# Kernel optimization log

Measured on AMD Instinct MI355X. Metric: run time of the kernel, lower is better.

The kernel has to match this reference:

```python
import math
import jax, jax.numpy as jnp
from jax import lax

D_MODEL = 1024
BATCH = 8
SEQ = 2048
DEPTH = 4
DEC_BATCH = 128
DEC_SEQ = 8
PAST_LEN = 8192

N_MIXERS = 3
N_ATTN_LAYERS = (DEPTH + 2) // 3
N_SSM_LAYERS = (DEPTH + 1) // 3
N_POOL_LAYERS = DEPTH // 3

HEAD_DIM = 64
N_HEADS = D_MODEL // HEAD_DIM
N_KV_HEADS = 4
GQA_GROUP = N_HEADS // N_KV_HEADS
WINDOW = 128
BLOCK_Q = 128
Q_DIM = N_HEADS * HEAD_DIM
KV_DIM = N_KV_HEADS * HEAD_DIM
QKV_DIM = Q_DIM + 2 * KV_DIM
REL_BUCKETS = 32
REL_MAX_DIST = 128

D_INNER = 2 * D_MODEL
SSM_HEAD_DIM = 64
SSM_HEADS = D_INNER // SSM_HEAD_DIM
SSM_GROUPS = 4
SSM_HEADS_PER_GROUP = SSM_HEADS // SSM_GROUPS
D_STATE = 128
CONV_WIDTH = 4
CONV_DIM = D_INNER + 2 * SSM_GROUPS * D_STATE
SSM_IN_DIM = D_INNER + CONV_DIM + SSM_HEADS
SSD_CHUNK = 128
RMS_EPS = 1e-5

POOL_WINDOWS = (2, 4, 8, 16)
POOL_GROUPS = len(POOL_WINDOWS)
POOL_GROUP_DIM = D_MODEL // POOL_GROUPS
POOL_STATE_LEN = max(POOL_WINDOWS) - 1

D_FF = -(-8 * D_MODEL // (3 * 256)) * 256

DEEPNORM_ALPHA = (2 * DEPTH) ** 0.25
DEEPNORM_BETA = (8 * DEPTH) ** -0.25
LN_EPS = 1e-5


def _layer_norm(x, g, b):
    xf = x.astype(jnp.float32)
    mu = xf.mean(-1, keepdims=True)
    var = jnp.square(xf - mu).mean(-1, keepdims=True)
    return (xf - mu) * lax.rsqrt(var + LN_EPS) * g + b


def _swiglu(x, wg, wu, wd):
    return (jax.nn.silu(x @ wg) * (x @ wu)) @ wd


def _t5_bucket(dist):
    n = jnp.maximum(dist, 0)
    max_exact = REL_BUCKETS // 2
    nf = jnp.maximum(n, 1).astype(jnp.float32)
    large = max_exact + (jnp.log(nf / max_exact) / math.log(REL_MAX_DIST / max_exact)
                         * (REL_BUCKETS - max_exact)).astype(jnp.int32)
    large = jnp.minimum(large, REL_BUCKETS - 1)
    return jnp.where(n < max_exact, n, large)


def _qkv(x, w_qkv, b_qkv):
    h = x @ w_qkv + b_qkv
    lead = x.shape[:-1]
    q = h[..., :Q_DIM].reshape(*lead, N_KV_HEADS, GQA_GROUP, HEAD_DIM)
    k = h[..., Q_DIM:Q_DIM + KV_DIM].reshape(*lead, N_KV_HEADS, HEAD_DIM)
    v = h[..., Q_DIM + KV_DIM:].reshape(*lead, N_KV_HEADS, HEAD_DIM)
    return q, k, v


def _sink_attention(q, k, v, dist, valid, rel_bias, sinks):
    s = jnp.einsum('...qkgd,...skd->...kgqs', q, k).astype(jnp.float32) * (HEAD_DIM ** -0.5)
    bias = rel_bias.astype(jnp.float32)[_t5_bucket(dist)]
    bias = jnp.moveaxis(bias, -1, 0).reshape(N_KV_HEADS, GQA_GROUP, *dist.shape)
    s = jnp.where(valid, s + bias, -jnp.inf)
    sink = sinks.astype(jnp.float32).reshape(N_KV_HEADS, GQA_GROUP, 1, 1)
    m = jnp.maximum(s.max(-1, keepdims=True), sink)
    p = jnp.exp(s - m)
    w = p / (p.sum(-1, keepdims=True) + jnp.exp(sink - m))
    return jnp.einsum('...kgqs,...skd->...qkgd', w, v.astype(jnp.float32))


def _swa_prompt(x, w_qkv, b_qkv, w_o, b_o, sinks, rel_bias):
    b, l, _ = x.shape
    nb = l // BLOCK_Q
    q, k, v = _qkv(x, w_qkv, b_qkv)
    qb = q.reshape(b, nb, BLOCK_Q, N_KV_HEADS, GQA_GROUP, HEAD_DIM)

    def band(t):
        tb = t.reshape(b, nb, BLOCK_Q, N_KV_HEADS, HEAD_DIM)
        prev = jnp.concatenate([jnp.zeros_like(tb[:, :1]), tb[:, :-1]], axis=1)
        return jnp.concatenate([prev, tb], axis=2)

    qi = jnp.arange(BLOCK_Q, dtype=jnp.int32)
    si = jnp.arange(2 * BLOCK_Q, dtype=jnp.int32)
    dist = qi[:, None] + BLOCK_Q - si[None, :]
    kpos = jnp.arange(nb, dtype=jnp.int32)[:, None] * BLOCK_Q + si[None, :] - BLOCK_Q
    valid = (dist >= 0) & (dist < WINDOW) & (kpos[:, None, :] >= 0)
    o = _sink_attention(qb, band(k), band(v), dist, valid[:, None, None], rel_bias, sinks)
    y = o.reshape(b, l, Q_DIM) @ w_o + b_o
    return y, k[:, -WINDOW:], v[:, -WINDOW:]


def _swa_sample(x, k_buf, v_buf, start, w_qkv, b_qkv, w_o, b_o, sinks, rel_bias):
    b, l, _ = x.shape
    q, k, v = _qkv(x, w_qkv, b_qkv)
    k_all = jnp.concatenate([k_buf.astype(k.dtype), k], axis=1)
    v_all = jnp.concatenate([v_buf.astype(v.dtype), v], axis=1)
    qpos = start + jnp.arange(l, dtype=jnp.int32)
    kpos = start - WINDOW + jnp.arange(WINDOW + l, dtype=jnp.int32)
    dist = qpos[:, None] - kpos[None, :]
    valid = (dist >= 0) & (dist < WINDOW)
    o = _sink_attention(q, k_all, v_all, dist, valid, rel_bias, sinks)
    y = o.reshape(b, l, Q_DIM) @ w_o + b_o
    return y, k_all[:, -WINDOW:], v_all[:, -WINDOW:]


def _ssd_scan(x, dt, a, bm, cm, h0, chunk):
    b, l = x.shape[:2]
    nc = l // chunk

    def to_chunks(t):
        return jnp.moveaxis(t.astype(jnp.float32).reshape(b, nc, chunk, *t.shape[2:]), 1, 0)

    causal = jnp.tril(jnp.ones((chunk, chunk), dtype=bool))[None, :, :, None, None]

    def step(h, inp):
        xc, dtc, bc, cc = inp
        acum = jnp.cumsum(dtc * a, axis=1)
        seg = acum[:, :, None] - acum[:, None, :]
        lmat = jnp.exp(jnp.where(causal, seg, -jnp.inf))
        cb = jnp.einsum('btgn,bsgn->btsg', cc, bc)
        w = cb[..., None] * lmat * dtc[:, None]
        y = jnp.einsum('btsgr,bsgrp->btgrp', w, xc)
        y = y + jnp.einsum('btgn,bgrpn->btgrp', cc, h) * jnp.exp(acum)[..., None]
        decay = jnp.exp(acum[:, -1:] - acum) * dtc
        h = h * jnp.exp(acum[:, -1])[..., None, None] + jnp.einsum('bsgn,bsgrp->bgrpn', bc, decay[..., None] * xc)
        return h, y

    h, ys = lax.scan(step, h0, (to_chunks(x), to_chunks(dt), to_chunks(bm), to_chunks(cm)))
    return jnp.moveaxis(ys, 0, 1).reshape(x.shape), h


def _mamba2(x, conv_state, ssm_state, w_in, conv_w, conv_b, dt_bias, a_log, d_skip, norm_w, w_out):
    b, l, _ = x.shape
    zxbcdt = x @ w_in
    z = zxbcdt[..., :D_INNER]
    xbc = zxbcdt[..., D_INNER:D_INNER + CONV_DIM]
    dt = zxbcdt[..., D_INNER + CONV_DIM:]
    xpad = jnp.concatenate([conv_state.astype(xbc.dtype), xbc], axis=1)
    conv = conv_b + sum(xpad[:, j:j + l] * conv_w[j] for j in range(CONV_WIDTH))
    xbc = jax.nn.silu(conv)
    gbn = SSM_GROUPS * D_STATE
    xs = xbc[..., :D_INNER].reshape(b, l, SSM_GROUPS, SSM_HEADS_PER_GROUP, SSM_HEAD_DIM)
    bm = xbc[..., D_INNER:D_INNER + gbn].reshape(b, l, SSM_GROUPS, D_STATE)
    cm = xbc[..., D_INNER + gbn:].reshape(b, l, SSM_GROUPS, D_STATE)
    dt = jax.nn.softplus(dt.astype(jnp.float32) + dt_bias).reshape(b, l, SSM_GROUPS, SSM_HEADS_PER_GROUP)
    a = -jnp.exp(a_log.astype(jnp.float32)).reshape(SSM_GROUPS, SSM_HEADS_PER_GROUP)
    h0 = ssm_state.astype(jnp.float32).reshape(b, SSM_GROUPS, SSM_HEADS_PER_GROUP, SSM_HEAD_DIM, D_STATE)
    y, h = _ssd_scan(xs, dt, a, bm, cm, h0, min(SSD_CHUNK, l))
    y = y + d_skip.reshape(SSM_GROUPS, SSM_HEADS_PER_GROUP, 1) * xs
    y = y.reshape(b, l, D_INNER) * jax.nn.silu(z.astype(jnp.float32))
    yg = y.reshape(b, l, SSM_GROUPS, D_INNER // SSM_GROUPS)
    yg = yg * lax.rsqrt(jnp.mean(yg * yg, -1, keepdims=True) + RMS_EPS)
    y = yg.reshape(b, l, D_INNER) * norm_w
    new_h = h.reshape(b, SSM_HEADS, SSM_HEAD_DIM, D_STATE)
    return y @ w_out, xpad[:, -(CONV_WIDTH - 1):], new_h


def _pool_mixer(x, prefix, start, pool_w, pool_scale):
    b, l, _ = x.shape
    xf = x.astype(jnp.float32)
    xp = jnp.concatenate([prefix.astype(jnp.float32), xf], axis=1)
    cs = jnp.concatenate([jnp.zeros((b, 1, D_MODEL), jnp.float32), jnp.cumsum(xp, axis=1)], axis=1)
    hi = cs[:, POOL_STATE_LEN + 1:]
    pos = start + jnp.arange(l, dtype=jnp.int32)
    outs = []
    for g, w in enumerate(POOL_WINDOWS):
        sl = slice(g * POOL_GROUP_DIM, (g + 1) * POOL_GROUP_DIM)
        lo = cs[:, POOL_STATE_LEN + 1 - w:POOL_STATE_LEN + 1 - w + l, sl]
        cnt = jnp.minimum(pos + 1, w).astype(jnp.float32)[None, :, None]
        diff = (hi[..., sl] - lo) / cnt - xf[..., sl]
        outs.append(diff @ pool_w[g])
    y = jnp.concatenate(outs, axis=-1) * pool_scale
    return y, xp[:, -POOL_STATE_LEN:]


def setup_inputs(seed: int = 0) -> dict:
    key = jax.random.key(seed)
    ks = iter(jax.random.split(key, 32))

    def nrm(shape, scale):
        return jax.random.normal(next(ks), shape, jnp.float32) * scale

    def unif(shape, lo, hi):
        return jax.random.uniform(next(ks), shape, jnp.float32, lo, hi)

    beta = DEEPNORM_BETA
    x_prompt = nrm((BATCH, SEQ, D_MODEL), 1.0)
    x_sample = nrm((DEC_BATCH, DEC_SEQ, D_MODEL), 1.0)
    cache_k = nrm((N_ATTN_LAYERS, DEC_BATCH, WINDOW, N_KV_HEADS, HEAD_DIM), 1.0)
    cache_v = nrm((N_ATTN_LAYERS, DEC_BATCH, WINDOW, N_KV_HEADS, HEAD_DIM), beta)
    state_conv = nrm((N_SSM_LAYERS, DEC_BATCH, CONV_WIDTH - 1, CONV_DIM), 1.0)
    state_ssm = nrm((N_SSM_LAYERS, DEC_BATCH, SSM_HEADS, SSM_HEAD_DIM, D_STATE), 0.1)
    state_pool = nrm((N_POOL_LAYERS, DEC_BATCH, POOL_STATE_LEN, D_MODEL), 1.0)
    rel_bias = nrm((REL_BUCKETS, N_HEADS), 0.5)
    w_qk = nrm((N_ATTN_LAYERS, D_MODEL, Q_DIM + KV_DIM), D_MODEL ** -0.5)
    w_v = nrm((N_ATTN_LAYERS, D_MODEL, KV_DIM), D_MODEL ** -0.5 * beta)
    attn_w_qkv = jnp.concatenate([w_qk, w_v], axis=-1)
# ... rest of the reference not shown
```

## Files before the change

kernel.hip:

```cpp
#include <hip/hip_runtime.h>
#include <cstdio>
#include <cstdint>

#define LAS __attribute__((address_space(3)))
#define GAS __attribute__((address_space(1)))
typedef unsigned short bf16_t;
typedef short bf16x8 __attribute__((ext_vector_type(8)));
typedef float f32x4 __attribute__((ext_vector_type(4)));
typedef float f32x2 __attribute__((ext_vector_type(2)));
typedef unsigned u32x4 __attribute__((ext_vector_type(4)));
typedef unsigned u32x2 __attribute__((ext_vector_type(2)));

constexpr int D = 1024;
constexpr int PB = 8, PL = 2048, MP = PB * PL;
constexpr int SB = 128, SL = 8, MS = SB * SL;
constexpr int M = MP + MS;
constexpr int NKV = 4, HD = 64, NHQ = 16, WIN = 128;
constexpr int QKV_N = 1536, KCOL = 1024, VCOL = 1280;
constexpr int FF = 2816, GU_N = 2 * FF;
constexpr int DI = 2048, CONV_D = 3072, SSM_IN = 5152, SSM_INP = 5376, SH = 32, SP = 64, SN = 128;
constexpr int XBC_COL = 2048, DT_COL = 5120;
constexpr int DEPTH = 4;
constexpr float LN_EPS = 1e-5f, RMS_EPS = 1e-5f;
constexpr float ALPHA = 1.6817928305074290f;

constexpr size_t O_Y = 0;
constexpr size_t O_KP = (size_t)M * D;
constexpr size_t O_VP = O_KP + (size_t)2 * PB * WIN * 256;
constexpr size_t O_CP = O_VP + (size_t)2 * PB * WIN * 256;
constexpr size_t O_SP = O_CP + (size_t)PB * 3 * CONV_D;
constexpr size_t O_PP = O_SP + (size_t)PB * SH * SP * SN;
constexpr size_t O_KS = O_PP + (size_t)PB * 15 * D;
constexpr size_t O_VS = O_KS + (size_t)2 * SB * WIN * 256;
constexpr size_t O_CS = O_VS + (size_t)2 * SB * WIN * 256;
constexpr size_t O_SS = O_CS + (size_t)SB * 3 * CONV_D;
constexpr size_t O_PS = O_SS + (size_t)SB * SH * SP * SN;
constexpr size_t O_END = O_PS + (size_t)SB * 15 * D;
static_assert(O_END == 74645504, "output size");

constexpr size_t MiB = 1u << 20;
constexpr size_t WS_CTL = 0, CTL_ZERO_BYTES = 1 * MiB;
constexpr size_t WS_WQKV = 1 * MiB;
constexpr size_t WS_WO = WS_WQKV + 6 * MiB;
constexpr size_t WS_WIN = WS_WO + 4 * MiB;
constexpr size_t WS_WOUT = WS_WIN + 11 * MiB;
constexpr size_t WS_WPOOL = WS_WOUT + 4 * MiB;
constexpr size_t WS_WGU = WS_WPOOL + 1 * MiB;
constexpr size_t WS_WD = WS_WGU + 44 * MiB;
constexpr size_t WS_XB = WS_WD + 22 * MiB;
constexpr size_t WS_Z = WS_XB + 34 * MiB;
constexpr size_t WS_BIG = WS_Z + 68 * MiB;
constexpr size_t WS_QKV = WS_BIG;
constexpr size_t WS_O = WS_BIG + 52 * MiB;
constexpr size_t WS_H = WS_BIG;
constexpr size_t WS_ZX = WS_BIG;
constexpr size_t WS_Y = WS_BIG + 180 * MiB;
constexpr size_t WS_DIFF = WS_BIG;
constexpr size_t WS_END = WS_BIG + 250 * MiB;
static_assert(WS_END <= 512 * MiB, "d_ws map");

__device__ __forceinline__ unsigned f2bf(float f) { unsigned u = __builtin_bit_cast(unsigned, f); return (u + 0x7fffu + ((u >> 16) & 1u)) >> 16; }
__device__ __forceinline__ unsigned pk2(float lo, float hi) { return f2bf(lo) | (f2bf(hi) << 16); }
__device__ __forceinline__ float bflo(unsigned w) { return __builtin_bit_cast(float, w << 16); }
__device__ __forceinline__ float bfhi(unsigned w) { return __builtin_bit_cast(float, w & 0xffff0000u); }
__device__ __forceinline__ float bf1(bf16_t h) { return __builtin_bit_cast(float, (unsigned)h << 16); }
__device__ __forceinline__ float silu_f(float x) { return x / (1.0f + __expf(-x)); }
__device__ __forceinline__ float wave_sum(float v) {
#pragma unroll
    for (int o = 1; o < 64; o <<= 1) v += __shfl_xor(v, o);
    return v;
}
__device__ __forceinline__ float wave_max(float v) {
#pragma unroll
    for (int o = 1; o < 64; o <<= 1) v = fmaxf(v, __shfl_xor(v, o));
    return v;
}

namespace pg8 {
#define PG8_LAS __attribute__((address_space(3)))
constexpr int BM = 256, BK = 64, HALF = 128, HTB = HALF * BK * 2  , STAGE_BYTES = 8 * HTB, NXCD = 8, WGM = 8;

__host__ __device__ __forceinline__ int lds_byte(int r, int c) { const int st = (r >> 4) * 2 + (c >> 5), rr = r & 15, cc = c & 31, ob = rr * 64 + cc * 2; return st * 1024 + (ob ^ (((ob >> 9) & 1) << 5)); }
__host__ __device__ __forceinline__ void stage_rc(int b, int& R, int& C) { const int st = b / 1024, sb = b % 1024, swz = sb ^ (((sb >> 9) & 1) << 5); R = (st >> 1) * 16 + swz / 64; C = (st & 1) * 32 + (swz % 64) / 2; }
__host__ __device__ __forceinline__ int perm32(int rho) { const int n = rho >> 4, i = rho & 15; return 8 * (i >> 2) + 4 * n + (i & 3); }

struct Unit { int pm, pn; };
struct Gemm { const bf16_t* A; const bf16_t* Bt; int M, N, K, lda, ldb; size_t a_pn_bytes; };

struct StaticOrder {
    int nM, nN, nwg, G, c;
    __host__ __device__ void init(int M_, int N_, int G_, int c_) { nM = M_ / BM; nN = N_ / BM; nwg = nM * nN; G = G_; c = c_; }
    __host__ __device__ bool next(int i, Unit& u) const {
        const long L = (long)i * G + c; if (L >= nwg) return false;
        int wgid = (int)L; { const int q = nwg / NXCD, r = nwg % NXCD, xcd = wgid % NXCD, off = wgid / NXCD; wgid = (xcd < r ? xcd * (q + 1) : r * (q + 1) + (xcd - r) * q) + off; }
        const int nig = WGM * nN, gid = wgid / nig, fm = gid * WGM, gsz = (nM - fm) < WGM ? (nM - fm) : WGM;
        u.pm = fm + ((wgid % nig) % gsz); u.pn = (wgid % nig) / gsz; return true;
    }
    __device__ __forceinline__ void a_ready(const Unit&) const {}
    __device__ __forceinline__ void done(const Unit&) const {}
};


struct EpiBf16Side {
    static constexpr bool PERM = true, AFTER_DRAIN = false;
    bf16_t* O; const float* bias; float* out; int mode, j;
    __device__ __forceinline__ void operator()(const f32x4 (&acc)[2][2][4][2], const Unit& u, int wr, int wc, int fr, int fq) const {
        const int ldc = mode == 0 ? QKV_N : SSM_INP;
        const int side_lo = mode == 0 ? KCOL : XBC_COL, side_hi = mode == 0 ? QKV_N : DT_COL, split = mode == 0 ? VCOL : (1 << 30), side_w = mode == 0 ? 256 : CONV_D;
        const int tailP = mode == 0 ? WIN : 3, rowsP = tailP, tailS = mode == 0 ? SL : 3, rowsS = mode == 0 ? WIN : 3;
        const int colt = u.pn * BM;
        const int c8 = colt + wc * 32 + 8 * fq;
        f32x4 bv[2][2];
#pragma unroll
        for (int bj = 0; bj < 2; ++bj)
#pragma unroll
            for (int n = 0; n < 2; ++n) bv[bj][n] = bias ? *(const f32x4*)(bias + c8 + bj * HALF + 4 * n) : (f32x4){0.f, 0.f, 0.f, 0.f};
        const bool has_side = (colt >= side_lo) && (colt < side_hi);
        const bool second = colt >= split;
        const int corg = second ? split : side_lo;
        float* sideP = out + (mode == 0 ? (second ? O_VP : O_KP) + (size_t)j * PB * WIN * 256 : O_CP);
        float* sideS = out + (mode == 0 ? (second ? O_VS : O_KS) + (size_t)j * SB * WIN * 256 : O_CS);
#pragma unroll
        for (int ai = 0; ai < 2; ++ai)
#pragma unroll
            for (int m = 0; m < 4; ++m) {
                const int row = u.pm * BM + ai * HALF + wr * 64 + m * 16 + fr;
                bf16_t* rowp = O + (size_t)row * ldc + c8;
                float* sp = nullptr;
                if (has_side) {
                    if (row < MP) { const int pos = row & (PL - 1), b = row >> 11; if (pos >= PL - tailP) sp = sideP + ((size_t)b * rowsP + (pos - (PL - tailP))) * side_w; }
                    else { const int rs = row - MP, b = rs >> 3, i = rs & 7; if (i >= SL - tailS) sp = sideS + ((size_t)b * rowsS + (rowsS - tailS) + (i - (SL - tailS))) * side_w; }
                }
#pragma unroll
                for (int bj = 0; bj < 2; ++bj) {
                    const f32x4 v0 = acc[ai][bj][m][0] + bv[bj][0], v1 = acc[ai][bj][m][1] + bv[bj][1];
                    u32x4 w; w.x = pk2(v0[0], v0[1]); w.y = pk2(v0[2], v0[3]); w.z = pk2(v1[0], v1[1]); w.w = pk2(v1[2], v1[3]);
                    *(u32x4*)(rowp + bj * HALF) = w;
                    if (sp) { float* q = sp + (c8 + bj * HALF - corg); *(f32x4*)q = v0; *(f32x4*)(q + 4) = v1; }
                }
                asm volatile("" ::: "memory");
            }
    }
};

struct EpiSwiGLU {
// ... 300 lines not shown
              o0 = __builtin_amdgcn_mfma_f32_32x32x16_bf16(__builtin_bit_cast(bf16x8, aw), pb, o0, 0, 0, 0); }
            { const u32x2 lo = *(const LAS u32x2*)(vp + 32 * AT_VSTR), hi = *(const LAS u32x2*)(vp + 32 * AT_VSTR + 8); const u32x4 aw = {lo.x, lo.y, hi.x, hi.y};
              o1 = __builtin_amdgcn_mfma_f32_32x32x16_bf16(__builtin_bit_cast(bf16x8, aw), pb, o1, 0, 0, 0); }
        }
#pragma unroll
    for (int rg = 0; rg < 4; ++rg) {
        u32x2 w0, w1;
        w0.x = pk2(o0[4 * rg] * inv, o0[4 * rg + 1] * inv); w0.y = pk2(o0[4 * rg + 2] * inv, o0[4 * rg + 3] * inv);
        w1.x = pk2(o1[4 * rg] * inv, o1[4 * rg + 1] * inv); w1.y = pk2(o1[4 * rg + 2] * inv, o1[4 * rg + 3] * inv);
        *(u32x2*)(orow + 8 * rg + 4 * h) = w0; *(u32x2*)(orow + 32 + 8 * rg + 4 * h) = w1;
    }
}

__device__ __forceinline__ void phase_attn(const bf16_t* QKV, bf16_t* O, const float* ck, const float* cv, const float* rel_bias, const float* sinks,
                                           float* kS, float* vS, LAS unsigned char* lds, int tid, int wave, int lane) {
    LAS float* tbl = (LAS float*)(lds + AT_TBL);
    LAS bf16_t* Ks = (LAS bf16_t*)(lds + AT_K);
    LAS bf16_t* Vts = (LAS bf16_t*)(lds + AT_V);
    for (int i = tid; i < 16 * 192; i += NTHREADS) { const int hd = i / 192, dist = (i - hd * 192) - 31; tbl[i] = (dist >= 0 && dist < WIN) ? rel_bias[t5_bucket(dist) * NHQ + hd] : -INFINITY; }
    const int l31 = lane & 31, h = lane >> 5;
    for (int u = blockIdx.x; u < 1024; u += gridDim.x) {
        __syncthreads();
        if (u < 512) {
            const int kv = u & 3, qb = (u >> 2) & 15, b = u >> 6;
            const int prow0 = b * PL + qb * 128 - 128;
#pragma unroll
            for (int i = 0; i < 4; ++i) { const int pi = tid + NTHREADS * i, r = pi >> 3, c = pi & 7;
                u32x4 v = {0u, 0u, 0u, 0u};
                if (qb > 0 || r >= 128) v = *(const u32x4*)(QKV + (size_t)(prow0 + r) * QKV_N + KCOL + kv * HD + c * 8);
                *(LAS u32x4*)(Ks + r * AT_KSTR + c * 8) = v; }
#pragma unroll
            for (int i = 0; i < 2; ++i) { const int task = tid + NTHREADS * i, kp = task >> 3, dc = task & 7;
                u32x4 v0 = {0u, 0u, 0u, 0u}, v1 = v0;
                if (qb > 0 || kp >= 64) { const bf16_t* vp = QKV + (size_t)(prow0 + 2 * kp) * QKV_N + VCOL + kv * HD + dc * 8; v0 = *(const u32x4*)vp; v1 = *(const u32x4*)(vp + QKV_N); }
                LAS unsigned* d = (LAS unsigned*)(Vts + (dc * 8) * AT_VSTR + 2 * kp);
                d[0 * (AT_VSTR / 2)] = (v0.x & 0xffffu) | (v1.x << 16); d[1 * (AT_VSTR / 2)] = (v0.x >> 16) | (v1.x & 0xffff0000u);
                d[2 * (AT_VSTR / 2)] = (v0.y & 0xffffu) | (v1.y << 16); d[3 * (AT_VSTR / 2)] = (v0.y >> 16) | (v1.y & 0xffff0000u);
                d[4 * (AT_VSTR / 2)] = (v0.z & 0xffffu) | (v1.z << 16); d[5 * (AT_VSTR / 2)] = (v0.z >> 16) | (v1.z & 0xffff0000u);
                d[6 * (AT_VSTR / 2)] = (v0.w & 0xffffu) | (v1.w << 16); d[7 * (AT_VSTR / 2)] = (v0.w >> 16) | (v1.w & 0xffff0000u); }
            __syncthreads();
            const int g = wave >> 1, qh = wave & 1, head = kv * 4 + g;
            const float sink = sinks[head];
#pragma unroll 1
            for (int sbk = 0; sbk < 2; ++sbk) {
                const int q0 = qh * 64 + sbk * 32;
                const size_t row = (size_t)b * PL + qb * 128 + q0 + l31;
                bf16x8 qf[4];
#pragma unroll
                for (int ds = 0; ds < 4; ++ds) qf[ds] = *(const bf16x8*)(QKV + row * QKV_N + head * HD + 16 * ds + 8 * h);
                attn_sub(Ks, Vts, tbl + head * 192, qf, q0, q0 + l31 + 128, qb == 0 ? 128 : 0, sink, O + row * D + head * HD, lane);
            }
        } else {
            const int us = u - 512, kv = us & 3, b = us >> 2;
            for (int pi = tid; pi < 160 * 8; pi += NTHREADS) { const int r = pi >> 3, c = pi & 7;
                u32x4 kw = {0u, 0u, 0u, 0u}, v0 = kw;
                if (r < WIN) { const size_t src = ((size_t)(b * WIN + r) * NKV + kv) * HD + c * 8;
                    const f32x4 a = *(const f32x4*)(ck + src), a2 = *(const f32x4*)(ck + src + 4), e = *(const f32x4*)(cv + src), e2 = *(const f32x4*)(cv + src + 4);
                    kw.x = pk2(a[0], a[1]); kw.y = pk2(a[2], a[3]); kw.z = pk2(a2[0], a2[1]); kw.w = pk2(a2[2], a2[3]);
                    v0.x = pk2(e[0], e[1]); v0.y = pk2(e[2], e[3]); v0.z = pk2(e2[0], e2[1]); v0.w = pk2(e2[2], e2[3]);
                    if (r >= SL) { const size_t dst = ((size_t)(b * WIN + r - SL) * NKV + kv) * HD + c * 8;
                        *(f32x4*)(kS + dst) = a; *(f32x4*)(kS + dst + 4) = a2; *(f32x4*)(vS + dst) = e; *(f32x4*)(vS + dst + 4) = e2; }
                } else if (r < WIN + SL) { const bf16_t* p = QKV + (size_t)(MP + b * SL + (r - WIN)) * QKV_N + kv * HD + c * 8; kw = *(const u32x4*)(p + KCOL); v0 = *(const u32x4*)(p + VCOL); }
                *(LAS u32x4*)(Ks + r * AT_KSTR + c * 8) = kw;
                LAS bf16_t* d = Vts + (c * 8) * AT_VSTR + r;
                d[0 * AT_VSTR] = (bf16_t)(v0.x & 0xffffu); d[1 * AT_VSTR] = (bf16_t)(v0.x >> 16); d[2 * AT_VSTR] = (bf16_t)(v0.y & 0xffffu); d[3 * AT_VSTR] = (bf16_t)(v0.y >> 16);
                d[4 * AT_VSTR] = (bf16_t)(v0.z & 0xffffu); d[5 * AT_VSTR] = (bf16_t)(v0.z >> 16); d[6 * AT_VSTR] = (bf16_t)(v0.w & 0xffffu); d[7 * AT_VSTR] = (bf16_t)(v0.w >> 16); }
            __syncthreads();
            if (wave == 0) {
                const int g = l31 >> 3, si = l31 & 7, head = kv * 4 + g;
                const size_t row = (size_t)MP + b * SL + si;
                bf16x8 qf[4];
#pragma unroll
                for (int ds = 0; ds < 4; ++ds) qf[ds] = *(const bf16x8*)(QKV + row * QKV_N + head * HD + 16 * ds + 8 * h);
                attn_sub(Ks, Vts, tbl + head * 192, qf, 0, 128 + si, 0, sinks[head], O + row * D + head * HD, lane);
            }
        }
    }
}

constexpr int SS_PT = 136;
constexpr int SS_BRM = 0, SS_CRM = 128 * SS_PT * 2, SS_BT = 2 * 128 * SS_PT * 2, SS_XT = 3 * 128 * SS_PT * 2, SS_H = SS_XT + 64 * SS_PT * 2, SS_F = SS_H + 64 * SS_PT * 2, SS_END = SS_F + 4 * 128 * 4;
static_assert(SS_END <= RING_BYTES, "SSD LDS");

__device__ __forceinline__ void ssd_prompt_unit(KP P, LAS unsigned char* lds, int b, int h, int tid, int wave, int lane) {
    const bf16_t* ZX = (const bf16_t*)(P->ws + WS_ZX); bf16_t* Y = (bf16_t*)(P->ws + WS_Y);
    const float* conv_w = P->in[14]; const float* conv_b = P->in[15];
    LAS bf16_t* Brm = (LAS bf16_t*)(lds + SS_BRM); LAS bf16_t* Crm = (LAS bf16_t*)(lds + SS_CRM); LAS bf16_t* Bt = (LAS bf16_t*)(lds + SS_BT);
    LAS bf16_t* Xt = (LAS bf16_t*)(lds + SS_XT); LAS bf16_t* Hs = (LAS bf16_t*)(lds + SS_H);
    LAS float* dtv = (LAS float*)(lds + SS_F); LAS float* acum = dtv + 128; LAS float* ea = acum + 128; LAS float* dec = ea + 128;
    const int g = h >> 3, l31 = lane & 31, hh = lane >> 5;
    const int tt = wave >> 1, pt = wave & 1;
    const float a = -__expf(P->in[17][h]), dtb = P->in[16][h], Dh = P->in[18][h];
    const size_t row0 = (size_t)b * PL;
    for (int i = tid; i < 64 * SS_PT / 2; i += NTHREADS) ((LAS unsigned*)Hs)[i] = 0u;
    f32x16 hacc = {0.f, 0.f, 0.f, 0.f, 0.f, 0.f, 0.f, 0.f, 0.f, 0.f, 0.f, 0.f, 0.f, 0.f, 0.f, 0.f};
#pragma unroll 1
    for (int c = 0; c < PL / 128; ++c) {
        const size_t rowc = row0 + (size_t)c * 128;
#pragma unroll 1
        for (int k = 0; k < 5; ++k) {
            const int item = tid + NTHREADS * k, seg = item / 320, ch = item - seg * 320;
            const int cc = ch < 64 ? h * 64 + ch : (ch < 192 ? DI + g * 128 + (ch - 64) : DI + 512 + g * 128 + (ch - 192));
            const bf16_t* src = ZX + (rowc + seg * 16) * SSM_INP + XBC_COL + cc;
            float raw[19];
#pragma unroll
            for (int i = 0; i < 19; ++i) raw[i] = (c == 0 && seg == 0 && i < 3) ? 0.f : bf1(src[(ptrdiff_t)(i - 3) * SSM_INP]);
            const float w0 = conv_w[cc], w1 = conv_w[CONV_D + cc], w2 = conv_w[2 * CONV_D + cc], w3 = conv_w[3 * CONV_D + cc], cb = conv_b[cc];
            float o[16];
#pragma unroll
            for (int i = 0; i < 16; ++i) o[i] = silu_f(cb + w0 * raw[i] + w1 * raw[i + 1] + w2 * raw[i + 2] + w3 * raw[i + 3]);
            u32x4 q0, q1;
            q0.x = pk2(o[0], o[1]); q0.y = pk2(o[2], o[3]); q0.z = pk2(o[4], o[5]); q0.w = pk2(o[6], o[7]);
            q1.x = pk2(o[8], o[9]); q1.y = pk2(o[10], o[11]); q1.z = pk2(o[12], o[13]); q1.w = pk2(o[14], o[15]);
            if (ch < 64) { LAS u32x4* d = (LAS u32x4*)(Xt + ch * SS_PT + seg * 16); d[0] = q0; d[1] = q1; }
            else if (ch < 192) { const int n = ch - 64; LAS u32x4* d = (LAS u32x4*)(Bt + n * SS_PT + seg * 16); d[0] = q0; d[1] = q1;
#pragma unroll
                for (int i = 0; i < 16; ++i) Brm[(seg * 16 + i) * SS_PT + n] = (bf16_t)f2bf(o[i]); }
            else { const int n = ch - 192;
#pragma unroll
                for (int i = 0; i < 16; ++i) Crm[(seg * 16 + i) * SS_PT + n] = (bf16_t)f2bf(o[i]); }
        }
        if (wave == 0) {
            const float r0 = bf1(ZX[(rowc + 2 * lane) * SSM_INP + DT_COL + h]) + dtb, r1 = bf1(ZX[(rowc + 2 * lane + 1) * SSM_INP + DT_COL + h]) + dtb;
            const float d0 = r0 > 20.f ? r0 : log1pf(__expf(r0)), d1 = r1 > 20.f ? r1 : log1pf(__expf(r1));
            const float c0 = d0 * a, c1 = c0 + d1 * a;
            float inc = c1;
#pragma unroll
            for (int o2 = 1; o2 < 64; o2 <<= 1) { const float v = __shfl_up(inc, o2); if (lane >= o2) inc += v; }
            const float pre = inc - c1, a0 = pre + c0, a1 = pre + c1;
            const float tot = __shfl(inc, 63);
            dtv[2 * lane] = d0; dtv[2 * lane + 1] = d1; acum[2 * lane] = a0; acum[2 * lane + 1] = a1;
            ea[2 * lane] = __expf(a0); ea[2 * lane + 1] = __expf(a1);
            dec[2 * lane] = __expf(tot - a0) * d0; dec[2 * lane + 1] = __expf(tot - a1) * d1;
        }
        __syncthreads();
        const int tcol = 32 * tt + l31;
        const float acum_t = acum[tcol];
        f32x16 yA = {0.f, 0.f, 0.f, 0.f, 0.f, 0.f, 0.f, 0.f, 0.f, 0.f, 0.f, 0.f, 0.f, 0.f, 0.f, 0.f}, yB = yA;
#pragma unroll 1
        for (int st = 0; st <= tt; ++st) {
            f32x16 gacc = {0.f, 0.f, 0.f, 0.f, 0.f, 0.f, 0.f, 0.f, 0.f, 0.f, 0.f, 0.f, 0.f, 0.f, 0.f, 0.f};
#pragma unroll
            for (int ks = 0; ks < 8; ++ks) {
                const bf16x8 av = *(const LAS bf16x8*)(Brm + (32 * st + l31) * SS_PT + 16 * ks + 8 * hh);
                const bf16x8 bv = *(const LAS bf16x8*)(Crm + tcol * SS_PT + 16 * ks + 8 * hh);
                gacc = __builtin_amdgcn_mfma_f32_32x32x16_bf16(av, bv, gacc, 0, 0, 0);
            }
            float wv[16];
#pragma unroll
            for (int rg = 0; rg < 4; ++rg) {
                const int s0 = 32 * st + 8 * rg + 4 * hh;
                const f32x4 as = *(const LAS f32x4*)(acum + s0), ds = *(const LAS f32x4*)(dtv + s0);
#pragma unroll
                for (int e = 0; e < 4; ++e) { const float v = gacc[4 * rg + e] * __expf(acum_t - as[e]) * ds[e]; wv[4 * rg + e] = (s0 + e <= tcol) ? v : 0.f; }
            }
#pragma unroll
            for (int s2 = 0; s2 < 2; ++s2) {
                u32x4 pw; pw.x = pk2(wv[8 * s2 + 0], wv[8 * s2 + 1]); pw.y = pk2(wv[8 * s2 + 2], wv[8 * s2 + 3]); pw.z = pk2(wv[8 * s2 + 4], wv[8 * s2 + 5]); pw.w = pk2(wv[8 * s2 + 6], wv[8 * s2 + 7]);
                const LAS bf16_t* xp = Xt + (32 * pt + l31) * SS_PT + 32 * st + 16 * s2 + 4 * hh;
                const u32x2 lo = *(const LAS u32x2*)xp, hi = *(const LAS u32x2*)(xp + 8); const u32x4 xw = {lo.x, lo.y, hi.x, hi.y};
                yA = __builtin_amdgcn_mfma_f32_32x32x16_bf16(__builtin_bit_cast(bf16x8, pw), __builtin_bit_cast(bf16x8, xw), yA, 0, 0, 0);
            }
        }
#pragma unroll
        for (int ks = 0; ks < 8; ++ks) {
            const bf16x8 av = *(const LAS bf16x8*)(Crm + tcol * SS_PT + 16 * ks + 8 * hh);
            const bf16x8 bv = *(const LAS bf16x8*)(Hs + (32 * pt + l31) * SS_PT + 16 * ks + 8 * hh);
            yB = __builtin_amdgcn_mfma_f32_32x32x16_bf16(av, bv, yB, 0, 0, 0);
        }
        {
            const int pcol = 32 * pt + l31;
            bf16_t* yo = Y + rowc * DI + h * 64 + pcol;
#pragma unroll
            for (int rg = 0; rg < 4; ++rg) {
                const int t0 = 32 * tt + 8 * rg + 4 * hh;
                const f32x4 ev = *(const LAS f32x4*)(ea + t0);
                const u32x2 xw = *(const LAS u32x2*)(Xt + pcol * SS_PT + t0);
                const float x0 = bflo(xw.x), x1 = bfhi(xw.x), x2 = bflo(xw.y), x3 = bfhi(xw.y);
                yo[(size_t)(t0 + 0) * DI] = (bf16_t)f2bf(yA[4 * rg + 0] + ev[0] * yB[4 * rg + 0] + Dh * x0);
                yo[(size_t)(t0 + 1) * DI] = (bf16_t)f2bf(yA[4 * rg + 1] + ev[1] * yB[4 * rg + 1] + Dh * x1);
                yo[(size_t)(t0 + 2) * DI] = (bf16_t)f2bf(yA[4 * rg + 2] + ev[2] * yB[4 * rg + 2] + Dh * x2);
                yo[(size_t)(t0 + 3) * DI] = (bf16_t)f2bf(yA[4 * rg + 3] + ev[3] * yB[4 * rg + 3] + Dh * x3);
            }
        }
        {
            const float eT = ea[127];
#pragma unroll
            for (int r = 0; r < 16; ++r) hacc[r] *= eT;
#pragma unroll
            for (int ks = 0; ks < 8; ++ks) {
                const bf16x8 av = *(const LAS bf16x8*)(Bt + (32 * tt + l31) * SS_PT + 16 * ks + 8 * hh);
                const u32x4 xw = *(const LAS u32x4*)(Xt + (32 * pt + l31) * SS_PT + 16 * ks + 8 * hh);
                const f32x4 d0 = *(const LAS f32x4*)(dec + 16 * ks + 8 * hh), d1 = *(const LAS f32x4*)(dec + 16 * ks + 8 * hh + 4);
                u32x4 bw; bw.x = pk2(bflo(xw.x) * d0[0], bfhi(xw.x) * d0[1]); bw.y = pk2(bflo(xw.y) * d0[2], bfhi(xw.y) * d0[3]);
                bw.z = pk2(bflo(xw.z) * d1[0], bfhi(xw.z) * d1[1]); bw.w = pk2(bflo(xw.w) * d1[2], bfhi(xw.w) * d1[3]);
                hacc = __builtin_amdgcn_mfma_f32_32x32x16_bf16(av, __builtin_bit_cast(bf16x8, bw), hacc, 0, 0, 0);
            }
        }
        __syncthreads();
#pragma unroll
        for (int rg = 0; rg < 4; ++rg) { u32x2 w; w.x = pk2(hacc[4 * rg], hacc[4 * rg + 1]); w.y = pk2(hacc[4 * rg + 2], hacc[4 * rg + 3]);
            *(LAS u32x2*)(Hs + (32 * pt + l31) * SS_PT + 32 * tt + 8 * rg + 4 * hh) = w; }
    }
    float* ho = P->out + O_SP + (((size_t)b * SH + h) * SP + 32 * pt + l31) * SN + 32 * tt + 4 * hh;
#pragma unroll
    for (int rg = 0; rg < 4; ++rg) *(f32x4*)(ho + 8 * rg) = (f32x4){hacc[4 * rg], hacc[4 * rg + 1], hacc[4 * rg + 2], hacc[4 * rg + 3]};
    __syncthreads();
}

__device__ __forceinline__ void ssd_sample_unit(KP P, LAS unsigned char* lds, int b, int h, int tid) {
    const bf16_t* ZX = (const bf16_t*)(P->ws + WS_ZX); bf16_t* Y = (bf16_t*)(P->ws + WS_Y);
    const float* conv_w = P->in[14]; const float* conv_b = P->in[15]; const float* st_conv = P->in[4]; const float* st_ssm = P->in[5];
    LAS float* xs = (LAS float*)lds;
    LAS float* Bs = xs + SL * 64;
    LAS float* Cs = Bs + SL * 128;
    LAS float* ys = Cs + SL * 128;
    LAS float* dts = ys + SL * 64;
    LAS float* dAs = dts + SL;
    const int p = tid >> 3, nb = tid & 7, g = h >> 3;
    const size_t row0 = (size_t)MP + b * SL;
    const float a = -__expf(P->in[17][h]), dtb = P->in[16][h], Dh = P->in[18][h];
    float hr[16];
    const size_t hoff = (((size_t)b * SH + h) * SP + p) * SN + nb * 16;
#pragma unroll
    for (int i = 0; i < 4; ++i) { const f32x4 v = *(const f32x4*)(st_ssm + hoff + 4 * i); hr[4 * i] = v[0]; hr[4 * i + 1] = v[1]; hr[4 * i + 2] = v[2]; hr[4 * i + 3] = v[3]; }
#pragma unroll
    for (int k = 0; k < 5; ++k) {
        const int idx = tid + NTHREADS * k, t = idx / 320, ch = idx - t * 320;
        const int cc = ch < 64 ? h * 64 + ch : (ch < 192 ? DI + g * 128 + (ch - 64) : DI + 512 + g * 128 + (ch - 192));
        float v = conv_b[cc];
#pragma unroll
        for (int j = 0; j < 4; ++j) {
            const int tt = t - 3 + j;
            const float r = (tt >= 0) ? bf1(ZX[(row0 + tt) * SSM_INP + XBC_COL + cc]) : st_conv[((size_t)b * 3 + (3 + tt)) * CONV_D + cc];
            v += conv_w[j * CONV_D + cc] * r;
        }
        v = silu_f(v);
        if (ch < 64) xs[t * 64 + ch] = v; else if (ch < 192) Bs[t * 128 + (ch - 64)] = v; else Cs[t * 128 + (ch - 192)] = v;
    }
    if (tid < SL) {
        const float raw = bf1(ZX[(row0 + tid) * SSM_INP + DT_COL + h]) + dtb;
        const float dtv = raw > 20.f ? raw : log1pf(__expf(raw));
        dts[tid] = dtv; dAs[tid] = __expf(dtv * a);
    }
    __syncthreads();
#pragma unroll
    for (int t = 0; t < SL; ++t) {
        const float dA = dAs[t], xv = xs[t * 64 + p], xdt = xv * dts[t];
        float acc = 0.f;
#pragma unroll
        for (int i = 0; i < 4; ++i) {
            const f32x4 Bv = *(const LAS f32x4*)(Bs + t * 128 + nb * 16 + 4 * i), Cv = *(const LAS f32x4*)(Cs + t * 128 + nb * 16 + 4 * i);
#pragma unroll
            for (int e = 0; e < 4; ++e) { hr[4 * i + e] = hr[4 * i + e] * dA + xdt * Bv[e]; acc += Cv[e] * hr[4 * i + e]; }
        }
        acc += __shfl_xor(acc, 1); acc += __shfl_xor(acc, 2); acc += __shfl_xor(acc, 4);
        if (nb == 0) ys[t * 64 + p] = acc + Dh * xv;
    }
    float* ho = P->out + O_SS + hoff;
#pragma unroll
    for (int i = 0; i < 4; ++i) *(f32x4*)(ho + 4 * i) = (f32x4){hr[4 * i], hr[4 * i + 1], hr[4 * i + 2], hr[4 * i + 3]};
    __syncthreads();
    if (tid < SL * 32) { const int t = tid >> 5, c2 = (tid & 31) * 2;
        *(unsigned*)(Y + (row0 + t) * DI + h * 64 + c2) = pk2(ys[t * 64 + c2], ys[t * 64 + c2 + 1]); }
    __syncthreads();
}

__device__ __forceinline__ void phase_ssd(KP P, LAS unsigned char* lds, int tid, int wave, int lane) {
    for (int u = blockIdx.x; u < PB * SH; u += gridDim.x) ssd_prompt_unit(P, lds, u >> 5, u & 31, tid, wave, lane);
    for (int u = blockIdx.x; u < SB * SH; u += gridDim.x) ssd_sample_unit(P, lds, u >> 5, u & 31, tid);
}

__device__ __forceinline__ void phase_gnorm(KP P, int gw, int NGW, int lane) {
    const bf16_t* ZX = (const bf16_t*)(P->ws + WS_ZX); bf16_t* Y = (bf16_t*)(P->ws + WS_Y); const float* nw = P->in[19];
    for (int u = gw; u < M * 4; u += NGW) {
        const int row = u >> 2, c = (u & 3) * 512 + lane * 8;
        const u32x4 yw = *(const u32x4*)(Y + (size_t)row * DI + c), zw = *(const u32x4*)(ZX + (size_t)row * SSM_INP + c);
        float v[8];
        v[0] = bflo(yw.x) * silu_f(bflo(zw.x)); v[1] = bfhi(yw.x) * silu_f(bfhi(zw.x)); v[2] = bflo(yw.y) * silu_f(bflo(zw.y)); v[3] = bfhi(yw.y) * silu_f(bfhi(zw.y));
        v[4] = bflo(yw.z) * silu_f(bflo(zw.z)); v[5] = bfhi(yw.z) * silu_f(bfhi(zw.z)); v[6] = bflo(yw.w) * silu_f(bflo(zw.w)); v[7] = bfhi(yw.w) * silu_f(bfhi(zw.w));
        float ss = 0.f;
#pragma unroll
        for (int e = 0; e < 8; ++e) ss += v[e] * v[e];
        const float r = 1.0f / sqrtf(wave_sum(ss) * (1.0f / 512.0f) + RMS_EPS);
        const f32x4 w0 = *(const f32x4*)(nw + c), w1 = *(const f32x4*)(nw + c + 4);
        u32x4 o; o.x = pk2(v[0] * r * w0[0], v[1] * r * w0[1]); o.y = pk2(v[2] * r * w0[2], v[3] * r * w0[3]); o.z = pk2(v[4] * r * w1[0], v[5] * r * w1[1]); o.w = pk2(v[6] * r * w1[2], v[7] * r * w1[3]);
// ... 202 lines not shown
```

Measured before the change: 3.327 ms.

## Vectorize SSD prompt conv loads and use hardware bf16 packing

```diff
diff --git a/kernel.hip b/kernel.hip
--- a/kernel.hip
+++ b/kernel.hip
@@ -60,7 +60,8 @@
 static_assert(WS_END <= 512 * MiB, "d_ws map");
 
 __device__ __forceinline__ unsigned f2bf(float f) { unsigned u = __builtin_bit_cast(unsigned, f); return (u + 0x7fffu + ((u >> 16) & 1u)) >> 16; }
-__device__ __forceinline__ unsigned pk2(float lo, float hi) { return f2bf(lo) | (f2bf(hi) << 16); }
+typedef __bf16 bf16x2_hw __attribute__((ext_vector_type(2)));
+__device__ __forceinline__ unsigned pk2(float lo, float hi) { f32x2 v = {lo, hi}; return __builtin_bit_cast(unsigned, __builtin_convertvector(v, bf16x2_hw)); }
 __device__ __forceinline__ float bflo(unsigned w) { return __builtin_bit_cast(float, w << 16); }
 __device__ __forceinline__ float bfhi(unsigned w) { return __builtin_bit_cast(float, w & 0xffff0000u); }
 __device__ __forceinline__ float bf1(bf16_t h) { return __builtin_bit_cast(float, (unsigned)h << 16); }
@@ -527,13 +528,31 @@
 constexpr int SS_BRM = 0, SS_CRM = 128 * SS_PT * 2, SS_BT = 2 * 128 * SS_PT * 2, SS_XT = 3 * 128 * SS_PT * 2, SS_H = SS_XT + 64 * SS_PT * 2, SS_F = SS_H + 64 * SS_PT * 2, SS_END = SS_F + 4 * 128 * 4;
 static_assert(SS_END <= RING_BYTES, "SSD LDS");
 
-__device__ __forceinline__ void ssd_prompt_unit(KP P, LAS unsigned char* lds, int b, int h, int tid, int wave, int lane) {
+template <int NS, int HALF, bool ROWS>
+__device__ __forceinline__ void conv4(const u32x4 (&raw)[NS + 3], const float* conv_w, const float* conv_b, int cc, LAS bf16_t* rm, unsigned (&qT)[4][NS / 2]) {
+    const f32x4 w0 = *(const f32x4*)(conv_w + cc), w1 = *(const f32x4*)(conv_w + CONV_D + cc), w2 = *(const f32x4*)(conv_w + 2 * CONV_D + cc), w3 = *(const f32x4*)(conv_w + 3 * CONV_D + cc), cb = *(const f32x4*)(conv_b + cc);
+#define UNPK4(dst, q) do { const unsigned a_ = HALF ? q.z : q.x, b_ = HALF ? q.w : q.y; dst[0] = bflo(a_); dst[1] = bfhi(a_); dst[2] = bflo(b_); dst[3] = bfhi(b_); } while (0)
+    f32x4 r0, r1, r2, r3, prev;
+    UNPK4(r0, raw[0]); UNPK4(r1, raw[1]); UNPK4(r2, raw[2]);
+#pragma unroll
+    for (int i = 0; i < NS; ++i) {
+        UNPK4(r3, raw[i + 3]);
+        f32x4 v = cb + w0 * r0 + w1 * r1 + w2 * r2 + w3 * r3;
+        v[0] = silu_f(v[0]); v[1] = silu_f(v[1]); v[2] = silu_f(v[2]); v[3] = silu_f(v[3]);
+        r0 = r1; r1 = r2; r2 = r3;
+        if (ROWS) { u32x2 q; q.x = pk2(v[0], v[1]); q.y = pk2(v[2], v[3]); *(LAS u32x2*)(rm + i * SS_PT) = q; }
+        if (i & 1) { qT[0][i >> 1] = pk2(prev[0], v[0]); qT[1][i >> 1] = pk2(prev[1], v[1]); qT[2][i >> 1] = pk2(prev[2], v[2]); qT[3][i >> 1] = pk2(prev[3], v[3]); } else prev = v;
+    }
+#undef UNPK4
+}
+__device__ __forceinline__ void ssd_prompt_unit(KP P, LAS unsigned char* lds, int b, int h, int tid_in, int wave, int lane_in) {
+    int tid = tid_in, lane = lane_in;
     const bf16_t* ZX = (const bf16_t*)(P->ws + WS_ZX); bf16_t* Y = (bf16_t*)(P->ws + WS_Y);
     const float* conv_w = P->in[14]; const float* conv_b = P->in[15];
     LAS bf16_t* Brm = (LAS bf16_t*)(lds + SS_BRM); LAS bf16_t* Crm = (LAS bf16_t*)(lds + SS_CRM); LAS bf16_t* Bt = (LAS bf16_t*)(lds + SS_BT);
     LAS bf16_t* Xt = (LAS bf16_t*)(lds + SS_XT); LAS bf16_t* Hs = (LAS bf16_t*)(lds + SS_H);
     LAS float* dtv = (LAS float*)(lds + SS_F); LAS float* acum = dtv + 128; LAS float* ea = acum + 128; LAS float* dec = ea + 128;
-    const int g = h >> 3, l31 = lane & 31, hh = lane >> 5;
+    const int g = h >> 3;
     const int tt = wave >> 1, pt = wave & 1;
     const float a = -__expf(P->in[17][h]), dtb = P->in[16][h], Dh = P->in[18][h];
     const size_t row0 = (size_t)b * PL;
@@ -542,28 +561,41 @@
 #pragma unroll 1
     for (int c = 0; c < PL / 128; ++c) {
         const size_t rowc = row0 + (size_t)c * 128;
-#pragma unroll 1
-        for (int k = 0; k < 5; ++k) {
-            const int item = tid + NTHREADS * k, seg = item / 320, ch = item - seg * 320;
-            const int cc = ch < 64 ? h * 64 + ch : (ch < 192 ? DI + g * 128 + (ch - 64) : DI + 512 + g * 128 + (ch - 192));
-            const bf16_t* src = ZX + (rowc + seg * 16) * SSM_INP + XBC_COL + cc;
-            float raw[19];
-#pragma unroll
-            for (int i = 0; i < 19; ++i) raw[i] = (c == 0 && seg == 0 && i < 3) ? 0.f : bf1(src[(ptrdiff_t)(i - 3) * SSM_INP]);
-            const float w0 = conv_w[cc], w1 = conv_w[CONV_D + cc], w2 = conv_w[2 * CONV_D + cc], w3 = conv_w[3 * CONV_D + cc], cb = conv_b[cc];
-            float o[16];
-#pragma unroll
-            for (int i = 0; i < 16; ++i) o[i] = silu_f(cb + w0 * raw[i] + w1 * raw[i + 1] + w2 * raw[i + 2] + w3 * raw[i + 3]);
-            u32x4 q0, q1;
-            q0.x = pk2(o[0], o[1]); q0.y = pk2(o[2], o[3]); q0.z = pk2(o[4], o[5]); q0.w = pk2(o[6], o[7]);
-            q1.x = pk2(o[8], o[9]); q1.y = pk2(o[10], o[11]); q1.z = pk2(o[12], o[13]); q1.w = pk2(o[14], o[15]);
-            if (ch < 64) { LAS u32x4* d = (LAS u32x4*)(Xt + ch * SS_PT + seg * 16); d[0] = q0; d[1] = q1; }
-            else if (ch < 192) { const int n = ch - 64; LAS u32x4* d = (LAS u32x4*)(Bt + n * SS_PT + seg * 16); d[0] = q0; d[1] = q1;
-#pragma unroll
-                for (int i = 0; i < 16; ++i) Brm[(seg * 16 + i) * SS_PT + n] = (bf16_t)f2bf(o[i]); }
-            else { const int n = ch - 192;
-#pragma unroll
-                for (int i = 0; i < 16; ++i) Crm[(seg * 16 + i) * SS_PT + n] = (bf16_t)f2bf(o[i]); }
+        asm volatile("" : "+v"(tid), "+v"(lane));
+        const int l31 = lane & 31, hh = lane >> 5;
+        {
+            const int cg = tid & 31, seg = tid >> 5, isC = cg >> 4, n0 = (cg & 15) * 8;
+            const int cc = DI + isC * 512 + g * 128 + n0;
+            const bf16_t* src = ZX + (rowc + seg * 8) * SSM_INP + XBC_COL + cc;
+            const int xcg = tid & 7, xs2 = tid >> 3, p0 = xcg * 8;
+            const int xcc = h * 64 + p0;
+            const bf16_t* xsrc = ZX + (rowc + xs2 * 2) * SSM_INP + XBC_COL + xcc;
+            u32x4 raw[11], xraw[5];
+#pragma unroll
+            for (int i = 0; i < 11; ++i) raw[i] = (c == 0 && seg == 0 && i < 3) ? (u32x4){0u, 0u, 0u, 0u} : *(const u32x4*)(src + (ptrdiff_t)(i - 3) * SSM_INP);
+#pragma unroll
+            for (int i = 0; i < 5; ++i) xraw[i] = (c == 0 && xs2 * 2 - 3 + i < 0) ? (u32x4){0u, 0u, 0u, 0u} : *(const u32x4*)(xsrc + (ptrdiff_t)(i - 3) * SSM_INP);
+            LAS bf16_t* rm = (isC ? Crm : Brm) + (seg * 8) * SS_PT + n0;
+            unsigned qT[4][4];
+            conv4<8, 0, true>(raw, conv_w, conv_b, cc, rm, qT);
+            if (!isC) {
+#pragma unroll
+                for (int j = 0; j < 4; ++j) *(LAS u32x4*)(Bt + (n0 + j) * SS_PT + seg * 8) = (u32x4){qT[j][0], qT[j][1], qT[j][2], qT[j][3]};
+            }
+            __builtin_amdgcn_sched_barrier(0);
+            conv4<8, 1, true>(raw, conv_w, conv_b, cc + 4, rm + 4, qT);
+            if (!isC) {
+#pragma unroll
+                for (int j = 0; j < 4; ++j) *(LAS u32x4*)(Bt + (n0 + 4 + j) * SS_PT + seg * 8) = (u32x4){qT[j][0], qT[j][1], qT[j][2], qT[j][3]};
+            }
+            __builtin_amdgcn_sched_barrier(0);
+            unsigned qx[4][1];
+            conv4<2, 0, false>(xraw, conv_w, conv_b, xcc, nullptr, qx);
+#pragma unroll
+            for (int j = 0; j < 4; ++j) *(LAS unsigned*)(Xt + (p0 + j) * SS_PT + xs2 * 2) = qx[j][0];
+            conv4<2, 1, false>(xraw, conv_w, conv_b, xcc + 4, nullptr, qx);
+#pragma unroll
+            for (int j = 0; j < 4; ++j) *(LAS unsigned*)(Xt + (p0 + 4 + j) * SS_PT + xs2 * 2) = qx[j][0];
         }
         if (wave == 0) {
             const float r0 = bf1(ZX[(rowc + 2 * lane) * SSM_INP + DT_COL + h]) + dtb, r1 = bf1(ZX[(rowc + 2 * lane + 1) * SSM_INP + DT_COL + h]) + dtb;
@@ -647,6 +679,7 @@
         for (int rg = 0; rg < 4; ++rg) { u32x2 w; w.x = pk2(hacc[4 * rg], hacc[4 * rg + 1]); w.y = pk2(hacc[4 * rg + 2], hacc[4 * rg + 3]);
             *(LAS u32x2*)(Hs + (32 * pt + l31) * SS_PT + 32 * tt + 8 * rg + 4 * hh) = w; }
     }
+    const int l31 = lane & 31, hh = lane >> 5;
     float* ho = P->out + O_SP + (((size_t)b * SH + h) * SP + 32 * pt + l31) * SN + 32 * tt + 4 * hh;
 #pragma unroll
     for (int rg = 0; rg < 4; ++rg) *(f32x4*)(ho + 8 * rg) = (f32x4){hacc[4 * rg], hacc[4 * rg + 1], hacc[4 * rg + 2], hacc[4 * rg + 3]};
```

After: 3.110 ms. 6.5% less time.
